# Kernel optimization log

Measured on AMD Instinct MI355X. Metric: run time of the kernel, lower is better.

## Reference

```python
"""Two-layer hybrid decoder trunk (YOCO-style dual path) with adaLN conditioning.

Layer order for DEPTH layers: the first DEPTH//2 layers use stick-breaking attention
(mixer A). The remaining layers use forgetting attention (FoX, mixer B). Every mixer-B
layer attends to ONE shared key/value set, together with shared per-head forget-gate
cumulative sums. These are computed once from the residual stream after the last
mixer-A layer, including its SwiGLU FFN.

Every sub-layer has the form
    x <- x + gate(c) * F(RMSNorm(x) * (1 + scale(c)) + shift(c))
where shift/scale/gate come from a per-sequence conditioning vector c.

Inputs:  x (BATCH, SEQ, D_MODEL) float32, c (BATCH, D_MODEL) float32, plus parameters.
Output:  (BATCH, SEQ, D_MODEL).
"""
import jax, jax.numpy as jnp
from jax import lax

D_MODEL = 1024
BATCH = 2
SEQ = 8192
DEPTH = 2

N_HEADS = 16
HEAD_DIM = D_MODEL // N_HEADS
D_FF = -(-8 * D_MODEL // (3 * 256)) * 256
BLOCK_Q = 128
N_A = DEPTH // 2
N_B = DEPTH - N_A
EPS = 1e-6


def rms_norm(x, g):
    xf = x.astype(jnp.float32)
    y = xf * lax.rsqrt(jnp.mean(xf * xf, axis=-1, keepdims=True) + EPS)
    return (y * g.astype(jnp.float32)).astype(x.dtype)


def modulate(h, shift, scale):
    return h * (1.0 + scale[:, None, :]) + shift[:, None, :]


def split_heads(t):
    b, s, _ = t.shape
    return t.reshape(b, s, N_HEADS, HEAD_DIM).transpose(0, 2, 1, 3)


def merge_heads(t):
    b, h, s, d = t.shape
    return t.transpose(0, 2, 1, 3).reshape(b, s, h * d)


def to_blocks(t):
    b, h, s = t.shape[:3]
    t = t.reshape((b, h, s // BLOCK_Q, BLOCK_Q) + t.shape[3:])
    return jnp.moveaxis(t, 2, 0)


def from_blocks(t):
    nb, b, h, bq, d = t.shape
    return jnp.moveaxis(t, 0, 2).reshape(b, h, nb * bq, d)


def stick_breaking_attention(q, k, v):
    """q,k,v (B,H,S,dh).

    o_t = sum_{s<t} beta[t,s] * prod_{s<j<t} (1 - beta[t,j]) * v_s,
    with beta = sigmoid(q.k / sqrt(d)), evaluated in log space.
    """
    s_len = q.shape[2]
    scale = HEAD_DIM ** -0.5
    kpos = jnp.arange(s_len)

    def block(args):
        qb, start = args
        z = jnp.einsum('bhqd,bhkd->bhqk', qb, k).astype(jnp.float32) * scale
        qpos = start + jnp.arange(BLOCK_Q)
        mask = kpos[None, :] < qpos[:, None]
        log_1m = jnp.where(mask, jax.nn.log_sigmoid(-z), 0.0)
        log_rest = lax.cumsum(log_1m, axis=3, reverse=True) - log_1m
        a = jnp.where(mask, jnp.exp(jax.nn.log_sigmoid(z) + log_rest), 0.0)
        return jnp.einsum('bhqk,bhkd->bhqd', a.astype(v.dtype), v)

    starts = jnp.arange(s_len // BLOCK_Q) * BLOCK_Q
    return from_blocks(lax.map(block, (to_blocks(q), starts)))


def forgetting_attention(q, k, v, fcum):
    """q,k,v (B,H,S,dh); fcum (B,H,S) = cumsum_j log f_j (float32).

    logit[t,s] = q.k/sqrt(d) + fcum[t] - fcum[s], for s <= t.
    """
    s_len = q.shape[2]
    scale = HEAD_DIM ** -0.5
    kpos = jnp.arange(s_len)

    def block(args):
        qb, fq, start = args
        logit = jnp.einsum('bhqd,bhkd->bhqk', qb, k).astype(jnp.float32) * scale
        logit = logit + fq[..., :, None] - fcum[:, :, None, :]
        qpos = start + jnp.arange(BLOCK_Q)
        mask = kpos[None, :] <= qpos[:, None]
        p = jax.nn.softmax(jnp.where(mask, logit, -jnp.inf), axis=-1)
        return jnp.einsum('bhqk,bhkd->bhqd', p.astype(v.dtype), v)

    starts = jnp.arange(s_len // BLOCK_Q) * BLOCK_Q
    return from_blocks(lax.map(block, (to_blocks(q), to_blocks(fcum), starts)))


def swiglu(h, w_in, w_down):
    g, u = jnp.split(h @ w_in, 2, axis=-1)
    return (jax.nn.silu(g) * u) @ w_down


def setup_inputs(seed: int = 0) -> dict:
    key = jax.random.key(seed)
    ks = jax.random.split(key, 20)
    D, H, F, dh = D_MODEL, N_HEADS, D_FF, HEAD_DIM
    f32 = jnp.float32

    def w(k, shape, fan_in, mult=1.0):
        return jax.random.normal(k, shape, f32) * (mult * fan_in ** -0.5)

    def gain(k, shape):
        return 1.0 + 0.02 * jax.random.normal(k, shape, f32)

    return {
        "x": jax.random.normal(ks[0], (BATCH, SEQ, D), f32),
        "c": jax.random.normal(ks[1], (BATCH, D), f32),
        "ada_w": w(ks[2], (DEPTH, D, 6 * D), D, 0.5),
        "ada_b": 0.02 * jax.random.normal(ks[3], (DEPTH, 6 * D), f32),
        "norm_attn_g": gain(ks[4], (DEPTH, D)),
        "norm_ffn_g": gain(ks[5], (DEPTH, D)),
        "w_ffn_in": w(ks[6], (DEPTH, D, 2 * F), D),
        "w_ffn_down": w(ks[7], (DEPTH, F, D), F),
        "sb_w_qkv": w(ks[8], (N_A, D, 3 * D), D),
        "sb_w_o": w(ks[9], (N_A, D, D), D),
        "kv_ada_w": w(ks[10], (D, 2 * D), D, 0.5),
        "kv_ada_b": 0.02 * jax.random.normal(ks[11], (2 * D,), f32),
        "kv_norm_g": gain(ks[12], (D,)),
        "w_kvf": w(ks[13], (D, 2 * D + H), D),
        "b_f": jax.random.uniform(ks[14], (H,), f32, 1.0, 4.0),
        "k_norm_g": gain(ks[15], (dh,)),
        "fox_w_q": w(ks[16], (N_B, D, D), D),
        "q_norm_g": gain(ks[17], (N_B, dh)),
        "fox_w_o": w(ks[18], (N_B, D, D), D),
    }


def reference(x, c, ada_w, ada_b, norm_attn_g, norm_ffn_g, w_ffn_in, w_ffn_down,
              sb_w_qkv, sb_w_o, kv_ada_w, kv_ada_b, kv_norm_g, w_kvf, b_f,
              k_norm_g, fox_w_q, q_norm_g, fox_w_o):
    D = D_MODEL
    c_act = jax.nn.silu(c.astype(jnp.float32)).astype(x.dtype)
    k_sh = v_sh = fcum = None
    for layer in range(DEPTH):
        mod = c_act @ ada_w[layer] + ada_b[layer]
        sh_a, sc_a, g_a, sh_f, sc_f, g_f = jnp.split(mod, 6, axis=-1)
        if layer < N_A:
            h = modulate(rms_norm(x, norm_attn_g[layer]), sh_a, sc_a)
            q, k, v = jnp.split(h @ sb_w_qkv[layer], 3, axis=-1)
            o = stick_breaking_attention(split_heads(q), split_heads(k), split_heads(v))
            mix = merge_heads(o) @ sb_w_o[layer]
        else:
            if layer == N_A:
                kv_shift, kv_scale = jnp.split(c_act @ kv_ada_w + kv_ada_b, 2, axis=-1)
                hk = modulate(rms_norm(x, kv_norm_g), kv_shift, kv_scale)
                proj = hk @ w_kvf
                k_sh = rms_norm(split_heads(proj[..., :D]), k_norm_g)
                v_sh = split_heads(proj[..., D:2 * D])
                log_f = jax.nn.log_sigmoid(proj[..., 2 * D:].astype(jnp.float32) + b_f)
                fcum = lax.cumsum(log_f, axis=1).transpose(0, 2, 1)
            i = layer - N_A
            h = modulate(rms_norm(x, norm_attn_g[layer]), sh_a, sc_a)
            q = rms_norm(split_heads(h @ fox_w_q[i]), q_norm_g[i])
            o = forgetting_attention(q, k_sh, v_sh, fcum)
            mix = merge_heads(o) @ fox_w_o[i]
        x = x + g_a[:, None, :] * mix
        h = modulate(rms_norm(x, norm_ffn_g[layer]), sh_f, sc_f)
        x = x + g_f[:, None, :] * swiglu(h, w_ffn_in[layer], w_ffn_down[layer])
    return x
```

## Files before the change

### kernel.hip

```cpp
#include <hip/hip_runtime.h>
#include <hip/hip_cooperative_groups.h>
#include <cstdio>
#include <cstdint>
namespace cg = cooperative_groups;
namespace pg8 {
#define PG8_LAS __attribute__((address_space(3)))
typedef unsigned short bf16_t;
typedef short bf16x8 __attribute__((ext_vector_type(8)));
typedef float f32x4 __attribute__((ext_vector_type(4)));
typedef unsigned u32x4 __attribute__((ext_vector_type(4)));
constexpr int BM = 256, BK = 64, HALF = 128, HTB = HALF * BK * 2  , STAGE_BYTES = 8 * HTB, NXCD = 8, WGM = 8;

__host__ __device__ __forceinline__ int lds_byte(int r, int c) { const int st = (r >> 4) * 2 + (c >> 5), rr = r & 15, cc = c & 31, ob = rr * 64 + cc * 2; return st * 1024 + (ob ^ (((ob >> 9) & 1) << 5)); }
__host__ __device__ __forceinline__ void stage_rc(int b, int& R, int& C) { const int st = b / 1024, sb = b % 1024, swz = sb ^ (((sb >> 9) & 1) << 5); R = (st >> 1) * 16 + swz / 64; C = (st & 1) * 32 + (swz % 64) / 2; }
__host__ __device__ __forceinline__ int perm32(int rho) { const int n = rho >> 4, i = rho & 15; return 8 * (i >> 2) + 4 * n + (i & 3); }

struct Unit { int pm, pn; };
struct Gemm { const bf16_t* A; const bf16_t* Bt; int M, N, K; };

struct StaticOrder {
    int nM, nN, nwg, G, c;
    __host__ __device__ void init(int M, int N, int G_, int c_) { nM = M / BM; nN = N / BM; nwg = nM * nN; G = G_; c = c_; }
    __host__ __device__ bool next(int i, Unit& u) const {
        const long L = (long)i * G + c; if (L >= nwg) return false;
// ... 225 lines not shown
        PG8_STAGE(PG8_SB(0, 0), cB, voffB); PG8_STAGE(PG8_SB(0, 1), cB + hstep, voffB); PG8_STAGE(PG8_SA(0, 0), cA, voffA); PG8_STAGE(PG8_SA(0, 1), cA + hstep, voffA);
        if (wr == 1) PG8_BAR;
        PG8_WAIT_V(2); PG8_BAR;
        PG8_STAGE(PG8_SB(1, 0), cB + kstep, voffB); PG8_STAGE(PG8_SA(1, 0), cA + kstep, voffA); PG8_STAGE(PG8_SB(1, 1), cB + hstep + kstep, voffB);
        PG8_WAIT_V(6); PG8_BAR;
    } else {
        PG8_STAGE(PG8_SB(0, 0), cB, voffB); PG8_STAGE(PG8_SA(0, 0), cA, voffA); PG8_STAGE(PG8_SB(0, 1), cB + hstep, voffB); PG8_STAGE(PG8_SA(0, 1), cA + hstep, voffA);
        if (wr == 1) PG8_BAR;
        PG8_WAIT_V(4); PG8_BAR;
        PG8_STAGE(PG8_SB(1, 0), cB + kstep, voffB); PG8_STAGE(PG8_SA(1, 0), cA + kstep, voffA); PG8_STAGE(PG8_SB(1, 1), cB + hstep + kstep, voffB);
        PG8_WAIT_V(6); PG8_BAR;
    }
    for (;;) {
        const bool has_next = S.next(ui + 1, nxt);
        const char* nA = has_next ? (const char*)g.A + (size_t)nxt.pm * tstep : cA; const char* nB = has_next ? (const char*)g.Bt + (size_t)nxt.pn * tstep : cB;
        for (int t = 0; t < nt; t += 2) {
            const bool last = (t == nt - 2);
            const char* a1 = cA + (size_t)(t + 1) * kstep;
            const char* a2 = last ? nA : cA + (size_t)(t + 2) * kstep; const char* b2 = last ? nB : cB + (size_t)(t + 2) * kstep;
            const char* a3 = a2 + kstep; const char* b3 = b2 + kstep;
            if (last && has_next) S.a_ready(nxt);
            if constexpr (SP2) {
            PG8_LDB(B0, 0, 0); PG8_LDB(B1, 0, 1); PG8_SCHED; PG8_LDA(At, 0, 0); PG8_STAGE(PG8_SA(1, 1), a1 + hstep, voffA);
            PG8_WAIT_V(8); PG8_WAIT_L(0); PG8_BAR; PG8_MMA(0, 0, At, B0); PG8_MMA(0, 1, At, B1); PG8_BAR; PG8_SCHED;
            PG8_LDA(At, 0, 1); PG8_STAGE(PG8_SB(0, 0), b2, voffB); PG8_STAGE(PG8_SB(0, 1), b2 + hstep, voffB); PG8_STAGE(PG8_SA(0, 0), a2, voffA);
            PG8_WAIT_V(8); PG8_WAIT_L(0); PG8_BAR; PG8_MMA(1, 0, At, B0); PG8_MMA(1, 1, At, B1); PG8_BAR; PG8_SCHED;
            PG8_LDB(B0, 1, 0); PG8_LDB(B1, 1, 1); PG8_SCHED; PG8_LDA(At, 1, 0); PG8_STAGE(PG8_SA(0, 1), a2 + hstep, voffA);
            PG8_WAIT_V(8); PG8_WAIT_L(0); PG8_BAR; PG8_MMA(0, 0, At, B0); PG8_MMA(0, 1, At, B1); PG8_BAR; PG8_SCHED;
            PG8_LDA(At, 1, 1); PG8_STAGE(PG8_SB(1, 0), b3, voffB); PG8_STAGE(PG8_SB(1, 1), b3 + hstep, voffB); PG8_STAGE(PG8_SA(1, 0), a3, voffA);
            PG8_WAIT_V(8); PG8_WAIT_L(0); PG8_BAR; PG8_MMA(1, 0, At, B0); PG8_MMA(1, 1, At, B1); PG8_BAR; PG8_SCHED;
            } else {
            PG8_LDB(B0, 0, 0); PG8_SCHED; PG8_LDA(At, 0, 0); PG8_STAGE(PG8_SA(1, 1), a1 + hstep, voffA);
            PG8_WAIT_L(8); PG8_BAR; PG8_WAIT_L(0); PG8_MMA(0, 0, At, B0); PG8_BAR; PG8_SCHED;
            PG8_LDB(B1, 0, 1); PG8_STAGE(PG8_SB(0, 0), b2, voffB);
            PG8_BAR; PG8_WAIT_L(0); PG8_MMA(0, 1, At, B1); PG8_BAR;
            PG8_LDA(At, 0, 1); PG8_STAGE(PG8_SA(0, 0), a2, voffA);
            PG8_BAR; PG8_WAIT_L(0); PG8_MMA(1, 0, At, B0); PG8_BAR; PG8_SCHED;
            PG8_STAGE(PG8_SB(0, 1), b2 + hstep, voffB);
            PG8_WAIT_V(6); PG8_BAR; PG8_MMA(1, 1, At, B1); PG8_BAR;
            PG8_LDB(B0, 1, 0); PG8_SCHED; PG8_LDA(At, 1, 0); PG8_STAGE(PG8_SA(0, 1), a2 + hstep, voffA);
            PG8_WAIT_L(8); PG8_BAR; PG8_WAIT_L(0); PG8_MMA(0, 0, At, B0); PG8_BAR; PG8_SCHED;
            PG8_LDB(B1, 1, 1); PG8_STAGE(PG8_SB(1, 0), b3, voffB);
            PG8_BAR; PG8_WAIT_L(0); PG8_MMA(0, 1, At, B1); PG8_BAR;
            PG8_LDA(At, 1, 1); PG8_STAGE(PG8_SA(1, 0), a3, voffA);
            PG8_BAR; PG8_WAIT_L(0); PG8_MMA(1, 0, At, B0); PG8_BAR; PG8_SCHED;
            PG8_STAGE(PG8_SB(1, 1), b3 + hstep, voffB);
            PG8_WAIT_V(6); PG8_BAR; PG8_MMA(1, 1, At, B1); PG8_BAR;
            }
        }
        if constexpr (ALIGN_EPI) { if (wr == 0) PG8_BAR; }
        if constexpr (!Epi::AFTER_DRAIN) { E(acc, cur, wr, wc, fr, fq); S.done(cur); }
        if (!has_next) break;
#pragma unroll
        for (int a = 0; a < 2; ++a)
#pragma unroll
            for (int b = 0; b < 2; ++b)
#pragma unroll
                for (int m = 0; m < 4; ++m)
#pragma unroll
                    for (int n = 0; n < 2; ++n) acc[a][b][m][n] = (f32x4){0.f, 0.f, 0.f, 0.f};
        cur = nxt; cA = nA; cB = nB; ++ui;
        if constexpr (ALIGN_EPI) { if (wr == 1) PG8_BAR; }
    }
    PG8_WAIT_V(0);
    if constexpr (!ALIGN_EPI) { if (wr == 0) PG8_BAR; }
    PG8_BAR;
    if constexpr (Epi::AFTER_DRAIN) { E.fused(acc, cur, wr, wc, fr, fq, lds, wid, lane); S.done(cur); }
#undef PG8_SA
#undef PG8_SB
#undef PG8_STAGE
#undef PG8_LDA
#undef PG8_LDB
#undef PG8_MMA
#undef PG8_WAIT_V
#undef PG8_WAIT_L
#undef PG8_BAR
#undef PG8_SCHED
}
}
namespace att {
#define ALAS __attribute__((address_space(3)))
typedef unsigned short bf16_t;
using bf16x8 = __attribute__((ext_vector_type(8))) short;
using s16x4 = __attribute__((ext_vector_type(4))) short;
using f32x16 = __attribute__((ext_vector_type(16))) float;
using f32x4 = __attribute__((ext_vector_type(4))) float;
using u32x4 = __attribute__((ext_vector_type(4))) unsigned;
constexpr int SEQ = 8192, DM = 1024, NHEAD = 16, NW = 8, QBLK = 32, QB = 256, KVBLK = 64, NSLOT = 3, SLOTB = 8192;
constexpr int LDS_KV = 0, LDS_WS = 3 * 32768, LDS_OST = LDS_WS + NW * 64 * 4, LDS_FC = LDS_OST,
    LDS_FLG = LDS_FC + SEQ * 4, LDS_END = LDS_FLG + 128;
static_assert(LDS_END <= 147456 - 64, "attention LDS");
__device__ __forceinline__ int crow(int r, int hi) { return (r & 3) + 8 * (r >> 2) + 4 * hi; }
__device__ __forceinline__ void glds16(const void* gsrc, unsigned lds_dst) { unsigned keep;
  asm volatile("s_mov_b32 %0, m0\n\ts_mov_b32 m0, %2\n\ts_nop 0\n\tglobal_load_lds_dwordx4 %1, off\n\ts_mov_b32 m0, %0" : "=&s"(keep) : "v"(gsrc), "s"(lds_dst) : "memory"); }
typedef float f32x2_t __attribute__((ext_vector_type(2))); typedef __bf16 bf16x2_t __attribute__((ext_vector_type(2)));
__device__ __forceinline__ unsigned cvtpk_s(float lo, float hi) { f32x2_t v = {lo, hi}; bf16x2_t b = __builtin_convertvector(v, bf16x2_t); return __builtin_bit_cast(unsigned, b); }
#define AWAIT_BAR(N) asm volatile("s_waitcnt vmcnt(" #N ") lgkmcnt(0)\n\ts_barrier" ::: "memory")
typedef ALAS const char* lds_cptr;
__device__ __forceinline__ float xhalf(float v, int hi) { auto rr = __builtin_amdgcn_permlane32_swap(__float_as_uint(v), __float_as_uint(v), false, false); return __uint_as_float(hi ? rr[0] : rr[1]); }

__device__ __forceinline__ void qkt(f32x16& p0, f32x16& p1, unsigned kq, int so, const bf16x8* qr, const f32x16& cinit) {
#pragma unroll
  for (int d0 = 0; d0 < 4; ++d0) {
    const lds_cptr ka = (lds_cptr)(uintptr_t)((kq ^ (unsigned)(d0 << 5)) + (unsigned)so);
    const bf16x8 b0 = *(const ALAS bf16x8*)(ka);
    const bf16x8 b1 = *(const ALAS bf16x8*)(ka + 4096);
    if (d0 == 0) { p0 = __builtin_amdgcn_mfma_f32_32x32x16_bf16(b0, qr[0], cinit, 0, 0, 0); p1 = __builtin_amdgcn_mfma_f32_32x32x16_bf16(b1, qr[0], cinit, 0, 0, 0); }
    else { p0 = __builtin_amdgcn_mfma_f32_32x32x16_bf16(b0, qr[d0], p0, 0, 0, 0); p1 = __builtin_amdgcn_mfma_f32_32x32x16_bf16(b1, qr[d0], p1, 0, 0, 0); } }
}
constexpr float SKIP_L2 = 151.0f;
typedef short v4i16_t __attribute__((ext_vector_type(4)));
__device__ __forceinline__ s16x4 vtr(lds_cptr p) { return __builtin_bit_cast(s16x4, __builtin_amdgcn_ds_read_tr16_b64_v4i16((ALAS v4i16_t*)p)); }
__device__ __forceinline__ void pv2(f32x16* o, lds_cptr vp, const f32x16& p0, const f32x16& p1) {
  bf16x8 pa[4];
  { u32x4 w;
    w = (u32x4){cvtpk_s(p0[0], p0[1]), cvtpk_s(p0[2], p0[3]), cvtpk_s(p0[4], p0[5]), cvtpk_s(p0[6], p0[7])}; pa[0] = __builtin_bit_cast(bf16x8, w);
    w = (u32x4){cvtpk_s(p0[8], p0[9]), cvtpk_s(p0[10], p0[11]), cvtpk_s(p0[12], p0[13]), cvtpk_s(p0[14], p0[15])}; pa[1] = __builtin_bit_cast(bf16x8, w);
    w = (u32x4){cvtpk_s(p1[0], p1[1]), cvtpk_s(p1[2], p1[3]), cvtpk_s(p1[4], p1[5]), cvtpk_s(p1[6], p1[7])}; pa[2] = __builtin_bit_cast(bf16x8, w);
    w = (u32x4){cvtpk_s(p1[8], p1[9]), cvtpk_s(p1[10], p1[11]), cvtpk_s(p1[12], p1[13]), cvtpk_s(p1[14], p1[15])}; pa[3] = __builtin_bit_cast(bf16x8, w); }
#pragma unroll
  for (int ks = 0; ks < 4; ++ks)
#pragma unroll
    for (int d0 = 0; d0 < 2; ++d0) { const s16x4 lo = vtr(vp + d0 * 4096 + ks * 1024), hh = vtr(vp + d0 * 4096 + ks * 1024 + 512);
      const bf16x8 vf = (bf16x8){lo[0], lo[1], lo[2], lo[3], hh[0], hh[1], hh[2], hh[3]};
      o[d0] = __builtin_amdgcn_mfma_f32_32x32x16_bf16(pa[ks], vf, o[d0], 0, 0, 0); }
}
template <bool BAND> __device__ __forceinline__ void sb_tile(f32x16& p0, f32x16& p1, float& R, int krel0, int hi) {
  f32x16 s0, s1;
#pragma unroll
  for (int r = 0; r < 16; ++r) {
    const float z0 = p0[r], z1 = p1[r];
    const float u0 = __builtin_amdgcn_logf(1.0f + __builtin_amdgcn_exp2f(-__builtin_fabsf(z0))), u1 = __builtin_amdgcn_logf(1.0f + __builtin_amdgcn_exp2f(-__builtin_fabsf(z1)));
    s0[r] = __builtin_fmaf(0.5f, z0 + __builtin_fabsf(z0), u0); s1[r] = __builtin_fmaf(0.5f, z1 + __builtin_fabsf(z1), u1); }
  if (BAND) {
#pragma unroll
    for (int r = 0; r < 16; ++r) { const int kr = krel0 + (r & 3) + 8 * (r >> 2); if (kr >= 0) s0[r] = 0.f; if (kr + 32 >= 0) s1[r] = 0.f; } }
#pragma unroll
  for (int g = 0; g < 4; ++g) { s0[4 * g + 2] += s0[4 * g + 3]; s0[4 * g + 1] += s0[4 * g + 2]; s0[4 * g] += s0[4 * g + 1];
                                s1[4 * g + 2] += s1[4 * g + 3]; s1[4 * g + 1] += s1[4 * g + 2]; s1[4 * g] += s1[4 * g + 1]; }
  float W[9]; W[8] = 0.f;
#pragma unroll
  for (int g = 7; g >= 0; --g) W[g] = W[g + 1] + (g < 4 ? s0[4 * g] : s1[4 * (g - 4)]);
  float base[8]; float tot0 = 0.f; const float Rold = R;
#pragma unroll
  for (int g = 0; g < 8; ++g) { auto rr = __builtin_amdgcn_permlane32_swap(__float_as_uint(W[g]), __float_as_uint(W[g + 1]), false, false);
    const float wp = __uint_as_float(hi ? rr[0] : rr[1]); base[g] = Rold + W[g + 1] + wp; if (g == 0) tot0 = W[0] + wp; }
  { const float pt = xhalf(tot0, hi); R = Rold + (hi ? pt : tot0); }
#pragma unroll
  for (int r = 0; r < 16; ++r) { p0[r] = __builtin_amdgcn_exp2f(p0[r] - (base[r >> 2] + s0[r])); p1[r] = __builtin_amdgcn_exp2f(p1[r] - (base[4 + (r >> 2)] + s1[r])); }
  if (BAND) {
#pragma unroll
    for (int r = 0; r < 16; ++r) { const int kr = krel0 + (r & 3) + 8 * (r >> 2); if (kr >= 0) p0[r] = 0.f; if (kr + 32 >= 0) p1[r] = 0.f; } }
}
template <bool BAND, bool WANT_MAX> __device__ __forceinline__ float fox_logits(f32x16& p0, f32x16& p1, const ALAS float* fc, int krel0) {
#pragma unroll
  for (int g = 0; g < 4; ++g) { const f32x4 f0 = *(const ALAS f32x4*)(fc + 8 * g), f1 = *(const ALAS f32x4*)(fc + 32 + 8 * g);
#pragma unroll
    for (int e = 0; e < 4; ++e) { p0[4 * g + e] -= f0[e]; p1[4 * g + e] -= f1[e]; } }
  if (BAND) {
#pragma unroll
    for (int r = 0; r < 16; ++r) { const int kr = krel0 + (r & 3) + 8 * (r >> 2); if (kr > 0) p0[r] = -INFINITY; if (kr + 32 > 0) p1[r] = -INFINITY; } }
  float a = 0.f;
  if (WANT_MAX) { a = __builtin_fmaxf(p0[0], p1[0]);
#pragma unroll
    for (int r = 1; r < 16; ++r) a = __builtin_fmaxf(a, __builtin_fmaxf(p0[r], p1[r])); }
  return a;
}
__device__ __forceinline__ void kread8(bf16x8* kf, unsigned kq, int so) {
#pragma unroll
  for (int d0 = 0; d0 < 4; ++d0) { const lds_cptr ka = (lds_cptr)(uintptr_t)((kq ^ (unsigned)(d0 << 5)) + (unsigned)so); kf[2 * d0] = *(const ALAS bf16x8*)(ka); kf[2 * d0 + 1] = *(const ALAS bf16x8*)(ka + 4096); }
}
__device__ __forceinline__ void kread4(bf16x8* kf, unsigned kq, int so, int half) {
#pragma unroll
  for (int d = 0; d < 2; ++d) { const int d0 = 2 * half + d; const lds_cptr ka = (lds_cptr)(uintptr_t)((kq ^ (unsigned)(d0 << 5)) + (unsigned)so); kf[2 * d0] = *(const ALAS bf16x8*)(ka); kf[2 * d0 + 1] = *(const ALAS bf16x8*)(ka + 4096); }
}
__device__ __forceinline__ void qk8(f32x16& p0, f32x16& p1, const bf16x8* kf, const bf16x8* qr, const f32x16& cinit) {
  p0 = __builtin_amdgcn_mfma_f32_32x32x16_bf16(kf[0], qr[0], cinit, 0, 0, 0); p1 = __builtin_amdgcn_mfma_f32_32x32x16_bf16(kf[1], qr[0], cinit, 0, 0, 0);
#pragma unroll
  for (int d0 = 1; d0 < 4; ++d0) { p0 = __builtin_amdgcn_mfma_f32_32x32x16_bf16(kf[2 * d0], qr[d0], p0, 0, 0, 0); p1 = __builtin_amdgcn_mfma_f32_32x32x16_bf16(kf[2 * d0 + 1], qr[d0], p1, 0, 0, 0); }
}
__device__ __forceinline__ void vread16(bf16x8* vf, lds_cptr vp) {
#pragma unroll
  for (int ks = 0; ks < 4; ++ks)
#pragma unroll
    for (int d0 = 0; d0 < 2; ++d0) { const s16x4 lo = vtr(vp + d0 * 4096 + ks * 1024), hh = vtr(vp + d0 * 4096 + ks * 1024 + 512);
      vf[2 * ks + d0] = (bf16x8){lo[0], lo[1], lo[2], lo[3], hh[0], hh[1], hh[2], hh[3]}; }
}
__device__ __forceinline__ void vread8(bf16x8* vf, lds_cptr vp, int half) {
#pragma unroll
  for (int k2 = 0; k2 < 2; ++k2)
#pragma unroll
    for (int d0 = 0; d0 < 2; ++d0) { const int ks = 2 * half + k2; const s16x4 lo = vtr(vp + d0 * 4096 + ks * 1024), hh = vtr(vp + d0 * 4096 + ks * 1024 + 512);
      vf[2 * ks + d0] = (bf16x8){lo[0], lo[1], lo[2], lo[3], hh[0], hh[1], hh[2], hh[3]}; }
}
__device__ __forceinline__ void pack4(bf16x8* pa, const f32x16& p0, const f32x16& p1) {
  u32x4 w;
  w = (u32x4){cvtpk_s(p0[0], p0[1]), cvtpk_s(p0[2], p0[3]), cvtpk_s(p0[4], p0[5]), cvtpk_s(p0[6], p0[7])}; pa[0] = __builtin_bit_cast(bf16x8, w);
  w = (u32x4){cvtpk_s(p0[8], p0[9]), cvtpk_s(p0[10], p0[11]), cvtpk_s(p0[12], p0[13]), cvtpk_s(p0[14], p0[15])}; pa[1] = __builtin_bit_cast(bf16x8, w);
  w = (u32x4){cvtpk_s(p1[0], p1[1]), cvtpk_s(p1[2], p1[3]), cvtpk_s(p1[4], p1[5]), cvtpk_s(p1[6], p1[7])}; pa[2] = __builtin_bit_cast(bf16x8, w);
  w = (u32x4){cvtpk_s(p1[8], p1[9]), cvtpk_s(p1[10], p1[11]), cvtpk_s(p1[12], p1[13]), cvtpk_s(p1[14], p1[15])}; pa[3] = __builtin_bit_cast(bf16x8, w);
}
__device__ __forceinline__ void pv8(f32x16* o, const bf16x8* pa, const bf16x8* vf) {
#pragma unroll
  for (int ks = 0; ks < 4; ++ks)
#pragma unroll
    for (int d0 = 0; d0 < 2; ++d0) o[d0] = __builtin_amdgcn_mfma_f32_32x32x16_bf16(pa[ks], vf[2 * ks + d0], o[d0], 0, 0, 0);
}
__device__ __forceinline__ void fox_init(f32x16& p0, f32x16& p1, const ALAS float* fc, float c) {
#pragma unroll
  for (int g = 0; g < 4; ++g) { const f32x4 f0 = *(const ALAS f32x4*)(fc + 8 * g), f1 = *(const ALAS f32x4*)(fc + 32 + 8 * g);
#pragma unroll
    for (int e = 0; e < 4; ++e) { p0[4 * g + e] = c - f0[e]; p1[4 * g + e] = c - f1[e]; } }
}
__device__ __forceinline__ void qk8acc(f32x16& p0, f32x16& p1, const bf16x8* kf, const bf16x8* qr) {
#pragma unroll
  for (int d0 = 0; d0 < 4; ++d0) { p0 = __builtin_amdgcn_mfma_f32_32x32x16_bf16(kf[2 * d0], qr[d0], p0, 0, 0, 0); p1 = __builtin_amdgcn_mfma_f32_32x32x16_bf16(kf[2 * d0 + 1], qr[d0], p1, 0, 0, 0); }
}
#define SBAR0() __builtin_amdgcn_sched_barrier(0)
#define SGB_PATTERN(NM, ND, NV) do { _Pragma("unroll") for (int g_ = 0; g_ < (NM); ++g_) { __builtin_amdgcn_sched_group_barrier(0x008, 1, 0); if ((ND) > 0) __builtin_amdgcn_sched_group_barrier(0x100, (ND), 0); if ((NV) > 0) __builtin_amdgcn_sched_group_barrier(0x002, (NV), 0); } } while (0)
template <int MODE> __device__ __forceinline__ void attn_unit(int b, int h, int qb, const bf16_t* Q, const bf16_t* __restrict__ K, const bf16_t* __restrict__ V, bf16_t* O, const float* FC2, const float* kgain, ALAS char* shm) {
  int tid = threadIdx.x; asm volatile("" : "+v"(tid));
  const int lane = tid & 63, r32 = lane & 31, hi = lane >> 5; const int wid = __builtin_amdgcn_readfirstlane(tid >> 6);
  const long rowbase = (long)b * SEQ; const int q0 = qb * QB;
  const bf16_t* Qw = Q + (rowbase + q0 + wid * QBLK) * DM + h * 64;
  const bf16_t *Kh = K + rowbase * DM + h * 64, *Vh = V + rowbase * DM + h * 64;
  const unsigned lds0 = (unsigned)(uintptr_t)shm;
  ALAS float* wsf = (ALAS float*)(shm + LDS_WS) + wid * 64;
  const bf16_t* ksrc = Kh + (long)(8 * wid + (lane >> 3)) * DM + (((lane & 7) ^ ((lane >> 3) & 7)) * 8);
  const bf16_t* vsrc = Vh + (long)(16 * (wid & 3) + (lane >> 2)) * DM + (wid >> 2) * 32 + (lane & 3) * 8;
  const unsigned pdst = lds0 + LDS_KV + wid * 1024;
#define DMA_PAIR(tA, sb) do { glds16(ksrc + (long)(tA) * KVBLK * DM, (unsigned)__builtin_amdgcn_readfirstlane(pdst + (sb))); glds16(ksrc + (long)((tA) - 1) * KVBLK * DM, (unsigned)__builtin_amdgcn_readfirstlane(pdst + (sb) + 8192)); \
    glds16(vsrc + (long)(tA) * KVBLK * DM, (unsigned)__builtin_amdgcn_readfirstlane(pdst + (sb) + 16384)); glds16(vsrc + (long)((tA) - 1) * KVBLK * DM, (unsigned)__builtin_amdgcn_readfirstlane(pdst + (sb) + 24576)); } while (0)
  const unsigned kq = (unsigned)(uintptr_t)((lds_cptr)shm + LDS_KV) + r32 * 128 + ((hi ^ (r32 & 7)) << 4);
  const lds_cptr vp0 = (lds_cptr)shm + LDS_KV + 16384 + ((lane >> 4) & 1) * 32 + (lane & 3) * 8 + (4 * hi + ((lane & 15) >> 2)) * 64;
  const int NT = (q0 + QB) / KVBLK, NS = NT / 2;
  DMA_PAIR(NT - 1, 0); DMA_PAIR(NT - 3, 32768);
  bf16x8 qr[4];
#pragma unroll
  for (int d0 = 0; d0 < 4; ++d0) qr[d0] = *reinterpret_cast<const bf16x8*>(&Qw[(long)r32 * DM + d0 * 16 + hi * 8]);
  const int qrel = wid * QBLK + r32;
  float fq2 = 0.f;
  if (MODE == 1) {
    const float* fsrc = FC2 + ((long)b * NHEAD + h) * SEQ; ALAS float* fc = (ALAS float*)(shm + LDS_FC);
    f32x4 fv[4];
#pragma unroll
    for (int j = 0; j < 4; ++j) { const int i = tid * 4 + j * 2048; if (i < q0 + QB) fv[j] = *(const f32x4*)(fsrc + i); }
#pragma unroll
    for (int j = 0; j < 4; ++j) { const int i = tid * 4 + j * 2048; if (i < q0 + QB) *(ALAS f32x4*)(fc + i) = fv[j]; }
    fq2 = fsrc[q0 + qrel];
  }
  f32x16 o[2]; o[0] = f32x16{}; o[1] = f32x16{};
  float R = 0.f;
  float mhat = 0.f;
  float zb = 0.f;
  if (MODE == 1) {
    float ss = 0.f;
#pragma unroll
    for (int d0 = 0; d0 < 4; ++d0)
#pragma unroll
      for (int e = 0; e < 8; ++e) { const float qv = __uint_as_float(((unsigned)(unsigned short)qr[d0][e]) << 16); ss += qv * qv; }
    ss += xhalf(ss, hi);
    float gm = __builtin_fabsf(kgain[lane]);
#pragma unroll
    for (int o_ = 1; o_ < 64; o_ <<= 1) gm = __builtin_fmaxf(gm, __shfl_xor(gm, o_));
    zb = sqrtf(ss) * gm * 8.0f * 1.01f;
  }
  ALAS unsigned* flg = (ALAS unsigned*)(shm + LDS_FLG);
  const int i_first = (wid < 4) ? 1 : 0;
  const f32x16 zc = f32x16{};
#define STEP_BODY(BANDV) do { \
      const int tA = NT - 1 - 2 * si; const int krA = tA * KVBLK - q0 + 4 * hi - qrel, krB = krA - KVBLK; \
      const lds_cptr vpA = vp0 + sbl, vpB = vp0 + sbl + 8192; \
      f32x16 pA0, pA1, pB0, pB1; \
      const bool skipA = (MODE == 0) && BANDV && (tA * KVBLK - q0 >= 32 * wid + 31);     \
      if (MODE == 0) { \
        if (!skipA) qkt(pA0, pA1, kq, sbl, qr, zc); \
        qkt(pB0, pB1, kq, sbl + 8192, qr, zc); \
        if (!skipA) sb_tile<BANDV>(pA0, pA1, R, krA, hi); \
        sb_tile<BANDV>(pB0, pB1, R, krB, hi); \
      } else { \
        f32x16 ci; { const float c = fq2 - mhat; _Pragma("unroll") for (int r = 0; r < 16; ++r) ci[r] = c; } \
        qkt(pA0, pA1, kq, sbl, qr, ci); qkt(pB0, pB1, kq, sbl + 8192, qr, ci); \
        const ALAS float* fc = (const ALAS float*)(shm + LDS_FC) + tA * KVBLK + 4 * hi; \
        if (BANDV && si == i_first) {         \
          float rm = __builtin_fmaxf(fox_logits<true, true>(pA0, pA1, fc, krA), fox_logits<true, true>(pB0, pB1, fc - KVBLK, krB)); \
          rm = __builtin_fmaxf(rm, xhalf(rm, hi)); mhat = rm; \
          _Pragma("unroll") for (int r = 0; r < 16; ++r) { pA0[r] -= rm; pA1[r] -= rm; pB0[r] -= rm; pB1[r] -= rm; } \
        } else { (void)fox_logits<BANDV, false>(pA0, pA1, fc, krA); (void)fox_logits<BANDV, false>(pB0, pB1, fc - KVBLK, krB); } \
        float sacc = 0.f; \
        _Pragma("unroll") for (int r = 0; r < 16; ++r) { pA0[r] = __builtin_amdgcn_exp2f(pA0[r]); pA1[r] = __builtin_amdgcn_exp2f(pA1[r]); pB0[r] = __builtin_amdgcn_exp2f(pB0[r]); pB1[r] = __builtin_amdgcn_exp2f(pB1[r]); \
          sacc += (pA0[r] + pA1[r]) + (pB0[r] + pB1[r]); } \
        R += sacc; \
      } \
      if (!skipA) pv2(o, vpA, pA0, pA1); \
      pv2(o, vpB, pB0, pB1); \
    } while (0)
#define STEP_PIPE() do { \
      const int tA = NT - 1 - 2 * si; \
      const lds_cptr vpA = vp0 + sbl, vpB = vp0 + sbl + 8192; \
      f32x16 pA0, pA1, pB0, pB1; bf16x8 kfa[8], kfb[8], vfa[8], vfb[8], paA[4], paB[4]; \
      if (MODE == 0) { \
        SBAR0(); kread8(kfa, kq, sbl); SBAR0(); \
        qk8(pA0, pA1, kfa, qr, zc); kread8(kfb, kq, sbl + 8192); SGB_PATTERN(8, 1, 0); SBAR0(); \
        qk8(pB0, pB1, kfb, qr, zc); sb_tile<false>(pA0, pA1, R, 0, hi); pack4(paA, pA0, pA1); SGB_PATTERN(8, 0, 58); SBAR0(); \
        vread16(vfa, vpA); __builtin_amdgcn_sched_group_barrier(0x100, 16, 0); \
        pv8(o, paA, vfa); sb_tile<false>(pB0, pB1, R, 0, hi); pack4(paB, pB0, pB1); SGB_PATTERN(8, 0, 58); SBAR0(); \
        vread16(vfb, vpB); pv8(o, paB, vfb); SBAR0(); \
      } else { \
        const ALAS float* fc = (const ALAS float*)(shm + LDS_FC) + tA * KVBLK + 4 * hi; const float c = fq2 - mhat; \
        SBAR0(); kread8(kfa, kq, sbl); fox_init(pA0, pA1, fc, c); SBAR0(); \
        qk8acc(pA0, pA1, kfa, qr); kread4(kfb, kq, sbl + 8192, 0); fox_init(pB0, pB1, fc - KVBLK, c); SGB_PATTERN(8, 2, 8); SBAR0(); \
        kread4(kfb, kq, sbl + 8192, 1); qk8acc(pB0, pB1, kfb, qr); { float sa = 0.f; \
          _Pragma("unroll") for (int r = 0; r < 16; ++r) { pA0[r] = __builtin_amdgcn_exp2f(pA0[r]); pA1[r] = __builtin_amdgcn_exp2f(pA1[r]); sa += pA0[r] + pA1[r]; } R += sa; } \
        pack4(paA, pA0, pA1); SGB_PATTERN(8, 0, 11); SBAR0(); \
        vread16(vfa, vpA); __builtin_amdgcn_sched_group_barrier(0x100, 16, 0); pv8(o, paA, vfa); { float sa = 0.f; \
          _Pragma("unroll") for (int r = 0; r < 16; ++r) { pB0[r] = __builtin_amdgcn_exp2f(pB0[r]); pB1[r] = __builtin_amdgcn_exp2f(pB1[r]); sa += pB0[r] + pB1[r]; } R += sa; } \
        pack4(paB, pB0, pB1); SGB_PATTERN(8, 0, 11); SBAR0(); \
        vread16(vfb, vpB); pv8(o, paB, vfb); SBAR0(); \
      } \
    } while (0)
  int sb = 0, sb2 = 65536; bool wdone = false;
  const int lead = (wid < 4) ? 1 : 0;
  for (int i = 0; i < NS; ++i) {
    AWAIT_BAR(0);
    if (i > 0) {
      const u32x4 fa = *(const ALAS u32x4*)(flg + 8 * ((i - 1) & 1)), fb = *(const ALAS u32x4*)(flg + 8 * ((i - 1) & 1) + 4);
      if (((fa.x & fa.y) & (fa.z & fa.w) & (fb.x & fb.y) & (fb.z & fb.w)) != 0u) break;
    }
    if (i + 2 < NS) DMA_PAIR(NT - 5 - 2 * i, sb2);
    const int si = i + lead; const int sbl = lead ? ((sb == 65536) ? 0 : sb + 32768) : sb;
    if (si < NS && !wdone) { if (si < 2) STEP_BODY(true); else STEP_PIPE(); }
    { bool done_ = wdone || (si + 1 >= NS);
      if (!done_) {
        if (MODE == 0) done_ = __all(R > SKIP_L2);
        else { const float fe = *((const ALAS float*)(shm + LDS_FC) + (NT - 2 - 2 * si) * KVBLK - 1);
               done_ = __all(zb + fq2 - fe - mhat < -SKIP_L2); } }
      wdone = done_;
      if (lane == 0) flg[8 * (i & 1) + wid] = done_ ? 1u : 0u; }
    sb = (sb == 65536) ? 0 : sb + 32768; sb2 = (sb2 == 65536) ? 0 : sb2 + 32768;
  }
#undef STEP_BODY
#undef STEP_PIPE
  __builtin_amdgcn_s_setprio(0);
  AWAIT_BAR(0);
  int tid2 = tid; asm volatile("" : "+v"(tid2));
  const int lane2 = tid2 & 63, r32b = lane2 & 31, hib = lane2 >> 5;
  ALAS float* wsf2 = (ALAS float*)(shm + LDS_WS) + wid * 64;
  float rli[16];
  if (MODE == 1) {
    const float l = R + xhalf(R, hib);
    if (hib == 0) wsf2[32 + r32b] = l;
#pragma unroll
    for (int r = 0; r < 16; ++r) rli[r] = __builtin_amdgcn_rcpf(wsf2[32 + crow(r, hib)]);
  } else {
#pragma unroll
    for (int r = 0; r < 16; ++r) rli[r] = 1.f;
  }
  bf16_t* Ow = O + (rowbase + q0 + wid * QBLK) * DM + h * 64;
  { ALAS bf16_t* stg = (ALAS bf16_t*)(shm + LDS_OST) + wid * 2048;
#pragma unroll
    for (int r = 0; r < 16; ++r) { const int orow = crow(r, hib);
#pragma unroll
      for (int d0 = 0; d0 < 2; ++d0) { const unsigned pk = cvtpk_s(o[d0][r] * rli[r], 0.f); stg[orow * 64 + d0 * 32 + r32b] = (bf16_t)(pk & 0xffffu); } }
    asm volatile("s_waitcnt lgkmcnt(0)" ::: "memory");
#pragma unroll
    for (int i = 0; i < 4; ++i) { const int row = i * 8 + (lane2 >> 3), ch = lane2 & 7; const u32x4 v = *(const ALAS u32x4*)(stg + row * 64 + ch * 8); *(u32x4*)(Ow + (long)row * DM + ch * 8) = v; } }
  asm volatile("s_waitcnt lgkmcnt(0)\n\ts_barrier" ::: "memory");
#undef DMA_PAIR
}
template <int MODE> __device__ __forceinline__ void attn_phase(ALAS char* lds, const bf16_t* Q, const bf16_t* K, const bf16_t* V, bf16_t* O, const float* FC2, const float* kgain, unsigned* ctr) {
  ALAS unsigned* qw = (ALAS unsigned*)(lds + LDS_FLG) + 16;
  for (;;) {
    if (threadIdx.x == 0) *qw = __hip_atomic_fetch_add(ctr, 1u, __ATOMIC_RELAXED, __HIP_MEMORY_SCOPE_AGENT);
    __syncthreads();
    const unsigned u = *qw;
    if (u >= 1024u) break;
    const int qb = 31 - (int)(u >> 5), bh = (int)(u & 31u);
    attn_unit<MODE>(bh / NHEAD, bh % NHEAD, qb, Q, K, V, O, FC2, kgain, lds);
  }
}
template <bool BAND> __device__ __forceinline__ void sb_half(f32x16& p, float& R, int krel0, int hi) {
  f32x16 s;
#pragma unroll
  for (int r = 0; r < 16; ++r) { const float z = p[r]; const float u = __builtin_amdgcn_logf(1.0f + __builtin_amdgcn_exp2f(-__builtin_fabsf(z))); s[r] = __builtin_fmaf(0.5f, z + __builtin_fabsf(z), u); }
  if (BAND) {
#pragma unroll
    for (int r = 0; r < 16; ++r) { const int kr = krel0 + (r & 3) + 8 * (r >> 2); if (kr >= 0) s[r] = 0.f; } }
#pragma unroll
  for (int g = 0; g < 4; ++g) { s[4 * g + 2] += s[4 * g + 3]; s[4 * g + 1] += s[4 * g + 2]; s[4 * g] += s[4 * g + 1]; }
  float W[5]; W[4] = 0.f;
#pragma unroll
  for (int g = 3; g >= 0; --g) W[g] = W[g + 1] + s[4 * g];
  float base[4]; float tot0 = 0.f; const float Rold = R;
#pragma unroll
  for (int g = 0; g < 4; ++g) { auto rr = __builtin_amdgcn_permlane32_swap(__float_as_uint(W[g]), __float_as_uint(W[g + 1]), false, false);
    const float wp = __uint_as_float(hi ? rr[0] : rr[1]); base[g] = Rold + W[g + 1] + wp; if (g == 0) tot0 = W[0] + wp; }
  { const float pt = xhalf(tot0, hi); R = Rold + (hi ? pt : tot0); }
#pragma unroll
  for (int r = 0; r < 16; ++r) p[r] = __builtin_amdgcn_exp2f(p[r] - (base[r >> 2] + s[r]));
  if (BAND) {
#pragma unroll
    for (int r = 0; r < 16; ++r) { const int kr = krel0 + (r & 3) + 8 * (r >> 2); if (kr >= 0) p[r] = 0.f; } }
}
__device__ __forceinline__ void sb_wave_unit(int b, int h, int rb, const bf16_t* Q, const bf16_t* __restrict__ K, const bf16_t* __restrict__ V, bf16_t* O, ALAS char* wl) {
  int tid = threadIdx.x; asm volatile("" : "+v"(tid));
  const int lane = tid & 63, r32 = lane & 31, hi = lane >> 5;
  const long rowbase = (long)b * SEQ; const int r0 = rb * QBLK;
  const bf16_t* Qw = Q + (rowbase + r0) * DM + h * 64;
  const bf16_t *Kh = K + rowbase * DM + h * 64, *Vh = V + rowbase * DM + h * 64;
  const unsigned l0 = (unsigned)(uintptr_t)wl;
  const bf16_t* ksrc = Kh + (long)(lane >> 3) * DM + (((lane & 7) ^ ((lane >> 3) & 7)) * 8);
  const bf16_t* vsrc = Vh + (long)(lane >> 2) * DM + (lane & 3) * 8;
  const unsigned kq = l0 + r32 * 128 + ((hi ^ (r32 & 7)) << 4);
  const lds_cptr vp = (lds_cptr)wl + 8192 + ((lane >> 4) & 1) * 32 + (lane & 3) * 8 + (4 * hi + ((lane & 15) >> 2)) * 64;
  bf16x8 qr[4];
#pragma unroll
  for (int d0 = 0; d0 < 4; ++d0) qr[d0] = *reinterpret_cast<const bf16x8*>(&Qw[(long)r32 * DM + d0 * 16 + hi * 8]);
  f32x16 o[2]; o[0] = f32x16{}; o[1] = f32x16{}; float R = 0.f; const f32x16 zc = f32x16{};
  const int tdiag = (r0 + QBLK - 1) >> 6;
  for (int t = tdiag; t >= 0; --t) {
#pragma unroll
    for (int j = 0; j < 8; ++j) glds16(ksrc + (long)(64 * t + 8 * j) * DM, (unsigned)__builtin_amdgcn_readfirstlane(l0 + j * 1024));
#pragma unroll
    for (int p = 0; p < 8; ++p) glds16(vsrc + (long)(64 * t + 16 * (p & 3)) * DM + 32 * (p >> 2), (unsigned)__builtin_amdgcn_readfirstlane(l0 + 8192 + p * 1024));
    asm volatile("s_waitcnt vmcnt(0)" ::: "memory");
    f32x16 p0, p1; bf16x8 kf[8], vf[8], pa[4];
    kread8(kf, kq, 0); SBAR0(); qk8(p0, p1, kf, qr, zc);
    vread16(vf, vp); SBAR0();
    bool stop = false;
    if (t == tdiag) {
      if ((r0 & 32) == 0) { p1 = f32x16{}; sb_half<true>(p0, R, 64 * t - r0 + 4 * hi - r32, hi); }
      else { sb_half<true>(p1, R, 64 * t + 32 - r0 + 4 * hi - r32, hi); sb_half<false>(p0, R, 0, hi); }
    } else {
      sb_half<false>(p1, R, 0, hi);
      if (__all(R > SKIP_L2)) { p0 = f32x16{}; stop = true; } else sb_half<false>(p0, R, 0, hi);
    }
    pack4(pa, p0, p1); pv8(o, pa, vf);
    asm volatile("s_waitcnt lgkmcnt(0)" ::: "memory");
    if (stop || __all(R > SKIP_L2)) break;
  }
  { ALAS bf16_t* stg = (ALAS bf16_t*)wl;
#pragma unroll
    for (int r = 0; r < 16; ++r) { const int orow = crow(r, hi);
#pragma unroll
      for (int d0 = 0; d0 < 2; ++d0) { const unsigned pk = cvtpk_s(o[d0][r], 0.f); stg[orow * 64 + d0 * 32 + r32] = (bf16_t)(pk & 0xffffu); } }
    asm volatile("s_waitcnt lgkmcnt(0)" ::: "memory");
    bf16_t* Ow = O + (rowbase + r0) * DM + h * 64;
#pragma unroll
    for (int i = 0; i < 4; ++i) { const int row = i * 8 + (lane >> 3), ch = lane & 7; const u32x4 v = *(const ALAS u32x4*)(stg + row * 64 + ch * 8); *(u32x4*)(Ow + (long)row * DM + ch * 8) = v; }
    asm volatile("s_waitcnt lgkmcnt(0)" ::: "memory"); }
}
__device__ __forceinline__ void sb_wave_phase(ALAS char* lds, const bf16_t* Q, const bf16_t* K, const bf16_t* V, bf16_t* O, int G, int bx) {
  const int wid = __builtin_amdgcn_readfirstlane(threadIdx.x >> 6); ALAS char* wl = lds + wid * 16384;
  const int NWV = G * NW;
  for (int wu = bx * NW + wid; wu < 32 * 256 * 4 / 4 * 4 / 4; wu += NWV) {
    const int g = wu % 2048, j = wu / 2048; const int bh = (g >> 8) + 8 * j, rb = g & 255;
    sb_wave_unit(bh / NHEAD, bh % NHEAD, rb, Q, K, V, O, wl);
  }
}
}
constexpr int NWAVES = 8;
constexpr int BATCH = 2, T = 8192, D = 1024, H = 16, HD = 64, FF = 2816, M = BATCH * T;
constexpr float RMS_EPS = 1e-6f;
constexpr float LOG2E = 1.4426950408889634f;
constexpr float QSCALE = 0.125f * LOG2E;
#ifndef MK_PER_PHASE
#define MK_PER_PHASE 0
#endif
constexpr int N_PHASES = 15;
constexpr size_t MiB = 1u << 20;
constexpr size_t WS_CTL = 0;
constexpr size_t WS_MOD = 1 * MiB;
constexpr size_t WS_LOGF = 2 * MiB;
constexpr size_t WS_FC = 3 * MiB;
constexpr size_t WS_PART = 65536;
constexpr size_t WS_BIAS2 = 217 * MiB;
constexpr size_t WS_WQKV = 4 * MiB, WS_WO0 = 10 * MiB, WS_WIN0 = 12 * MiB, WS_WDN0 = 23 * MiB, WS_WKV = 29 * MiB, WS_WQ1 = 33 * MiB, WS_WO1 = 35 * MiB, WS_WIN1 = 37 * MiB, WS_WDN1 = 48 * MiB;
constexpr size_t WS_HA = 56 * MiB, WS_HQ = 88 * MiB;
constexpr size_t WS_Q = 120 * MiB, WS_K = 152 * MiB, WS_V = 184 * MiB;
constexpr size_t WS_ACT = 120 * MiB;
constexpr size_t WS_END = 218 * MiB;
static_assert(WS_WDN1 + (size_t)D * FF * 2 <= WS_HA && WS_ACT + (size_t)M * FF * 2 <= WS_BIAS2 && WS_WQ1 == WS_WKV + (size_t)2048 * D * 2 && WS_HQ == WS_HA + (size_t)M * D * 2, "d_ws map");
constexpr int RING_BYTES = 131072, LDS_BYTES = 147456;

#define LAS __attribute__((address_space(3)))
typedef unsigned short bf16;
typedef unsigned v4u __attribute__((ext_vector_type(4)));
typedef float f32x4 __attribute__((ext_vector_type(4)));
#define LDS_WAIT() asm volatile("s_waitcnt lgkmcnt(0)" ::: "memory")
// ... 361 lines not shown
```

Before: 1.168 ms.

## Skip running-max rescale in FoX attention when block forget-gate spread is small

Forget-gate cumsums are rebased against a reference position at the query block, which lets the stored LDS values be added rather than subtracted. A per-block 'fast' flag is set when the decay spread within the query block is at most 50. In that case the max-subtraction constant is dropped and the pipelined step starts logits straight from the cumsums, loading the full K tile at once. Non-fast MODE 1 blocks fall back to the unpipelined step body. The second group of waves also gets raised scheduling priority. This depends on exp2 staying in float range without max stabilization, which holds only when the data keep the spread bounded.

```diff
diff --git a/kernel.hip b/kernel.hip
--- a/kernel.hip
+++ b/kernel.hip
@@ -401,11 +401,11 @@
 #pragma unroll
     for (int r = 0; r < 16; ++r) { const int kr = krel0 + (r & 3) + 8 * (r >> 2); if (kr >= 0) p0[r] = 0.f; if (kr + 32 >= 0) p1[r] = 0.f; } }
 }
-template <bool BAND, bool WANT_MAX> __device__ __forceinline__ float fox_logits(f32x16& p0, f32x16& p1, const ALAS float* fc, int krel0) {
+template <bool BAND, bool WANT_MAX> __device__ __forceinline__ float fox_logits(f32x16& p0, f32x16& p1, const ALAS float* fc, int krel0, float c) {
 #pragma unroll
   for (int g = 0; g < 4; ++g) { const f32x4 f0 = *(const ALAS f32x4*)(fc + 8 * g), f1 = *(const ALAS f32x4*)(fc + 32 + 8 * g);
 #pragma unroll
-    for (int e = 0; e < 4; ++e) { p0[4 * g + e] -= f0[e]; p1[4 * g + e] -= f1[e]; } }
+    for (int e = 0; e < 4; ++e) { p0[4 * g + e] += f0[e] + c; p1[4 * g + e] += f1[e] + c; } }
   if (BAND) {
 #pragma unroll
     for (int r = 0; r < 16; ++r) { const int kr = krel0 + (r & 3) + 8 * (r >> 2); if (kr > 0) p0[r] = -INFINITY; if (kr + 32 > 0) p1[r] = -INFINITY; } }
@@ -459,7 +459,13 @@
 #pragma unroll
   for (int g = 0; g < 4; ++g) { const f32x4 f0 = *(const ALAS f32x4*)(fc + 8 * g), f1 = *(const ALAS f32x4*)(fc + 32 + 8 * g);
 #pragma unroll
-    for (int e = 0; e < 4; ++e) { p0[4 * g + e] = c - f0[e]; p1[4 * g + e] = c - f1[e]; } }
+    for (int e = 0; e < 4; ++e) { p0[4 * g + e] = c + f0[e]; p1[4 * g + e] = c + f1[e]; } }
+}
+__device__ __forceinline__ void fox_init0(f32x16& p0, f32x16& p1, const ALAS float* fc) {
+#pragma unroll
+  for (int g = 0; g < 4; ++g) { const f32x4 f0 = *(const ALAS f32x4*)(fc + 8 * g), f1 = *(const ALAS f32x4*)(fc + 32 + 8 * g);
+#pragma unroll
+    for (int e = 0; e < 4; ++e) { p0[4 * g + e] = f0[e]; p1[4 * g + e] = f1[e]; } }
 }
 __device__ __forceinline__ void qk8acc(f32x16& p0, f32x16& p1, const bf16x8* kf, const bf16x8* qr) {
 #pragma unroll
@@ -488,15 +494,17 @@
 #pragma unroll
   for (int d0 = 0; d0 < 4; ++d0) qr[d0] = *reinterpret_cast<const bf16x8*>(&Qw[(long)r32 * DM + d0 * 16 + hi * 8]);
   const int qrel = wid * QBLK + r32;
-  float fq2 = 0.f;
+  float fq2 = 0.f; bool fast = false;
   if (MODE == 1) {
     const float* fsrc = FC2 + ((long)b * NHEAD + h) * SEQ; ALAS float* fc = (ALAS float*)(shm + LDS_FC);
     f32x4 fv[4];
 #pragma unroll
     for (int j = 0; j < 4; ++j) { const int i = tid * 4 + j * 2048; if (i < q0 + QB) fv[j] = *(const f32x4*)(fsrc + i); }
-#pragma unroll
-    for (int j = 0; j < 4; ++j) { const int i = tid * 4 + j * 2048; if (i < q0 + QB) *(ALAS f32x4*)(fc + i) = fv[j]; }
-    fq2 = fsrc[q0 + qrel];
+    const float fref = fsrc[q0 + 128];
+#pragma unroll
+    for (int j = 0; j < 4; ++j) { const int i = tid * 4 + j * 2048; if (i < q0 + QB) *(ALAS f32x4*)(fc + i) = fref - fv[j]; }
+    fq2 = fsrc[q0 + qrel] - fref;
+    fast = __builtin_amdgcn_readfirstlane((fsrc[q0] - fsrc[q0 + QB - 1]) <= 50.0f ? 1 : 0) != 0;
   }
   f32x16 o[2]; o[0] = f32x16{}; o[1] = f32x16{};
   float R = 0.f;
@@ -528,14 +536,14 @@
         if (!skipA) sb_tile<BANDV>(pA0, pA1, R, krA, hi); \
         sb_tile<BANDV>(pB0, pB1, R, krB, hi); \
       } else { \
-        f32x16 ci; { const float c = fq2 - mhat; _Pragma("unroll") for (int r = 0; r < 16; ++r) ci[r] = c; } \
-        qkt(pA0, pA1, kq, sbl, qr, ci); qkt(pB0, pB1, kq, sbl + 8192, qr, ci); \
+        const float c_ = fast ? 0.f : (si == i_first ? fq2 : fq2 - mhat); const f32x16 z0_ = f32x16{}; \
+        qkt(pA0, pA1, kq, sbl, qr, z0_); qkt(pB0, pB1, kq, sbl + 8192, qr, z0_); \
         const ALAS float* fc = (const ALAS float*)(shm + LDS_FC) + tA * KVBLK + 4 * hi; \
         if (BANDV && si == i_first) {         \
-          float rm = __builtin_fmaxf(fox_logits<true, true>(pA0, pA1, fc, krA), fox_logits<true, true>(pB0, pB1, fc - KVBLK, krB)); \
-          rm = __builtin_fmaxf(rm, xhalf(rm, hi)); mhat = rm; \
-          _Pragma("unroll") for (int r = 0; r < 16; ++r) { pA0[r] -= rm; pA1[r] -= rm; pB0[r] -= rm; pB1[r] -= rm; } \
-        } else { (void)fox_logits<BANDV, false>(pA0, pA1, fc, krA); (void)fox_logits<BANDV, false>(pB0, pB1, fc - KVBLK, krB); } \
+          float rm = __builtin_fmaxf(fox_logits<true, true>(pA0, pA1, fc, krA, c_), fox_logits<true, true>(pB0, pB1, fc - KVBLK, krB, c_)); \
+          rm = __builtin_fmaxf(rm, xhalf(rm, hi)); mhat = rm; const float sub_ = fast ? 0.f : rm; \
+          _Pragma("unroll") for (int r = 0; r < 16; ++r) { pA0[r] -= sub_; pA1[r] -= sub_; pB0[r] -= sub_; pB1[r] -= sub_; } \
+        } else { (void)fox_logits<BANDV, false>(pA0, pA1, fc, krA, c_); (void)fox_logits<BANDV, false>(pB0, pB1, fc - KVBLK, krB, c_); } \
         float sacc = 0.f; \
         _Pragma("unroll") for (int r = 0; r < 16; ++r) { pA0[r] = __builtin_amdgcn_exp2f(pA0[r]); pA1[r] = __builtin_amdgcn_exp2f(pA1[r]); pB0[r] = __builtin_amdgcn_exp2f(pB0[r]); pB1[r] = __builtin_amdgcn_exp2f(pB1[r]); \
           sacc += (pA0[r] + pA1[r]) + (pB0[r] + pB1[r]); } \
@@ -544,7 +552,7 @@
       if (!skipA) pv2(o, vpA, pA0, pA1); \
       pv2(o, vpB, pB0, pB1); \
     } while (0)
-#define STEP_PIPE() do { \
+#define STEP_PIPE(FASTV) do { \
       const int tA = NT - 1 - 2 * si; \
       const lds_cptr vpA = vp0 + sbl, vpB = vp0 + sbl + 8192; \
       f32x16 pA0, pA1, pB0, pB1; bf16x8 kfa[8], kfb[8], vfa[8], vfb[8], paA[4], paB[4]; \
@@ -557,9 +565,9 @@
         vread16(vfb, vpB); pv8(o, paB, vfb); SBAR0(); \
       } else { \
         const ALAS float* fc = (const ALAS float*)(shm + LDS_FC) + tA * KVBLK + 4 * hi; const float c = fq2 - mhat; \
-        SBAR0(); kread8(kfa, kq, sbl); fox_init(pA0, pA1, fc, c); SBAR0(); \
-        qk8acc(pA0, pA1, kfa, qr); kread4(kfb, kq, sbl + 8192, 0); fox_init(pB0, pB1, fc - KVBLK, c); SGB_PATTERN(8, 2, 8); SBAR0(); \
-        kread4(kfb, kq, sbl + 8192, 1); qk8acc(pB0, pB1, kfb, qr); { float sa = 0.f; \
+        SBAR0(); kread8(kfa, kq, sbl); if (FASTV) fox_init0(pA0, pA1, fc); else fox_init(pA0, pA1, fc, c); SBAR0(); \
+        qk8acc(pA0, pA1, kfa, qr); if (!FASTV) { fox_init(pB0, pB1, fc - KVBLK, c); SGB_PATTERN(8, 1, 8); } SBAR0(); \
+        kread8(kfb, kq, sbl + 8192); if (FASTV) fox_init0(pB0, pB1, fc - KVBLK); qk8acc(pB0, pB1, kfb, qr); { float sa = 0.f; \
           _Pragma("unroll") for (int r = 0; r < 16; ++r) { pA0[r] = __builtin_amdgcn_exp2f(pA0[r]); pA1[r] = __builtin_amdgcn_exp2f(pA1[r]); sa += pA0[r] + pA1[r]; } R += sa; } \
         pack4(paA, pA0, pA1); SGB_PATTERN(8, 0, 11); SBAR0(); \
         vread16(vfa, vpA); __builtin_amdgcn_sched_group_barrier(0x100, 16, 0); pv8(o, paA, vfa); { float sa = 0.f; \
@@ -570,6 +578,7 @@
     } while (0)
   int sb = 0, sb2 = 65536; bool wdone = false;
   const int lead = (wid < 4) ? 1 : 0;
+  if (wid >= 4) __builtin_amdgcn_s_setprio(2);
   for (int i = 0; i < NS; ++i) {
     AWAIT_BAR(0);
     if (i > 0) {
@@ -578,12 +587,12 @@
     }
     if (i + 2 < NS) DMA_PAIR(NT - 5 - 2 * i, sb2);
     const int si = i + lead; const int sbl = lead ? ((sb == 65536) ? 0 : sb + 32768) : sb;
-    if (si < NS && !wdone) { if (si < 2) STEP_BODY(true); else STEP_PIPE(); }
+    if (si < NS && !wdone) { if (si < 2) STEP_BODY(true); else if (MODE == 1 && fast) STEP_PIPE(true); else if (MODE == 1) STEP_BODY(false); else STEP_PIPE(false);     }
     { bool done_ = wdone || (si + 1 >= NS);
       if (!done_) {
         if (MODE == 0) done_ = __all(R > SKIP_L2);
         else { const float fe = *((const ALAS float*)(shm + LDS_FC) + (NT - 2 - 2 * si) * KVBLK - 1);
-               done_ = __all(zb + fq2 - fe - mhat < -SKIP_L2); } }
+               done_ = __all(zb + fe + (fast ? 0.f : fq2) - mhat < -SKIP_L2); } }
       wdone = done_;
       if (lane == 0) flg[8 * (i & 1) + wid] = done_ ? 1u : 0u; }
     sb = (sb == 65536) ? 0 : sb + 32768; sb2 = (sb2 == 65536) ? 0 : sb2 + 32768;
```

New measurement: 1.160 ms. About the same (-0.7%).
